# Kernel optimization log

Measured on AMD Instinct MI355X. Metric: run time of the kernel, lower is better.

The kernel has to match this reference:

```python
"""One layer of a conditioned hybrid decoder trunk (post-norm, DeepNorm residual scaling).

Layer = [half-step SwiGLU FFN] -> [parallel token mixing: multi-scale causal pooling branch ||
sliding-window GQA-with-sinks branch, merged by per-channel sigmoid gates] -> [half-step SwiGLU FFN].
Each sub-layer: u = x * (1 + scale_c) + shift_c ; x <- LayerNorm(alpha * x + w * (1 + gate_c) * f(u)),
with w = 1/2 for the two macaron FFNs and w = 1 for the token-mixing sub-layer.

Inputs:  x (BATCH, SEQ, D_MODEL) float32, c (BATCH, D_MODEL) float32, per-layer weights stacked on a
leading DEPTH axis.  Output: (BATCH, SEQ, D_MODEL).
"""
import jax, jax.numpy as jnp
from jax import lax
import numpy as np

D_MODEL = 2048
BATCH = 4
SEQ = 4096
DEPTH = 1

N_Q_HEADS = 16
N_KV_HEADS = 4
HEAD_DIM = 64
Q_GROUP = N_Q_HEADS // N_KV_HEADS
ATTN_WIDTH = N_Q_HEADS * HEAD_DIM
KV_WIDTH = N_KV_HEADS * HEAD_DIM
WINDOW = 128
BLOCK = 128
ROPE_THETA = 500000.0
ROT_DIM = HEAD_DIM // 4
POOL_WINDOWS = (2, 4, 8, 16)
N_POOL_GROUPS = len(POOL_WINDOWS)
POOL_WIDTH = D_MODEL // 2
POOL_GROUP = POOL_WIDTH // N_POOL_GROUPS
N_BRANCHES = 2
IN_SPLITS = (POOL_WIDTH, ATTN_WIDTH, KV_WIDTH, KV_WIDTH, D_MODEL, D_MODEL)
IN_WIDTH = sum(IN_SPLITS)
D_FF = 5504
N_SUBLAYERS = 3
LN_EPS = 1e-5
DN_ALPHA = (2 * DEPTH) ** 0.25
DN_BETA = (8 * DEPTH) ** -0.25


def layer_norm(x, g, b):
    xf = x.astype(jnp.float32)
    mu = jnp.mean(xf, axis=-1, keepdims=True)
    var = jnp.mean(jnp.square(xf - mu), axis=-1, keepdims=True)
    y = (xf - mu) * lax.rsqrt(var + LN_EPS)
    return (y * g.astype(jnp.float32) + b.astype(jnp.float32)).astype(x.dtype)


def modulate(x, shift, scale):
    return x * (1.0 + scale[:, None, :]) + shift[:, None, :]


def swiglu(u, w_gu, w_down):
    a, b = jnp.split(u @ w_gu, 2, axis=-1)
    return (jax.nn.silu(a) * b) @ w_down


def rope_partial(t, cos, sin):
    half = ROT_DIM // 2
    t1 = t[..., :half]
    t2 = t[..., half:ROT_DIM]
    c = cos[None, :, None, :].astype(t.dtype)
    s = sin[None, :, None, :].astype(t.dtype)
    return jnp.concatenate([t1 * c - t2 * s, t2 * c + t1 * s, t[..., ROT_DIM:]], axis=-1)


def pool_mixer(xp, w_pool, pool_scale):
    B, S, _ = xp.shape
    groups = xp.reshape(B, S, N_POOL_GROUPS, POOL_GROUP)
    t1 = jnp.arange(S) + 1
    outs = []
    for gi, w in enumerate(POOL_WINDOWS):
        xg = groups[:, :, gi, :].astype(jnp.float32)
        cs = jnp.cumsum(xg, axis=1)
        lag = jnp.pad(cs, ((0, 0), (w, 0), (0, 0)))[:, :S]
        count = jnp.minimum(t1, w).astype(jnp.float32)[None, :, None]
        outs.append((cs - lag) / count - xg)
    pooled = jnp.stack(outs, axis=2).astype(xp.dtype)
    mixed = jnp.einsum('bsgc,gcd->bsgd', pooled, w_pool)
    return mixed.reshape(B, S, POOL_WIDTH) * pool_scale


def sliding_window_attention(q, k, v, sinks):
    B, S = q.shape[0], q.shape[1]
    nb = S // BLOCK
    qb = q.reshape(B, nb, BLOCK, N_KV_HEADS, Q_GROUP, HEAD_DIM)

    def with_prev(t):
        tb = t.reshape(B, nb, BLOCK, N_KV_HEADS, HEAD_DIM)
        prev = jnp.pad(tb[:, :-1], ((0, 0), (1, 0), (0, 0), (0, 0), (0, 0)))
        return jnp.concatenate([prev, tb], axis=2)

    kw = with_prev(k)
    vw = with_prev(v)
    s = jnp.einsum('bnqhgd,bnkhd->bnhgqk', qb, kw,
                   preferred_element_type=jnp.float32) * (HEAD_DIM ** -0.5)
    qi = jnp.arange(BLOCK)[:, None]
    kj = jnp.arange(2 * BLOCK)[None, :]
    diff = qi - kj + BLOCK
    kpos = jnp.arange(nb)[:, None, None] * BLOCK - BLOCK + kj[None]
    valid = (diff >= 0)[None] & (diff < WINDOW)[None] & (kpos >= 0)
    s = jnp.where(valid[None, :, None, None], s, -1e30)
    sink = sinks.astype(jnp.float32).reshape(1, 1, N_KV_HEADS, Q_GROUP, 1, 1)
    m = jnp.maximum(jnp.max(s, axis=-1, keepdims=True), sink)
    p = jnp.exp(s - m)
    probs = p / (jnp.sum(p, axis=-1, keepdims=True) + jnp.exp(sink - m))
    o = jnp.einsum('bnhgqk,bnkhd->bnqhgd', probs.astype(v.dtype), vw)
    return o.reshape(B, S, ATTN_WIDTH)


def setup_inputs(seed: int = 0) -> dict:
    key = jax.random.key(seed)
    ks = jax.random.split(key, 24)
    f32 = jnp.float32
    L, D = DEPTH, D_MODEL

    def nrm(k, shape, std):
        return jax.random.normal(k, shape, f32) * std

    x = jax.random.normal(ks[0], (BATCH, SEQ, D), f32)
    c = jax.random.normal(ks[1], (BATCH, D), f32)
    w_ada = nrm(ks[2], (L, D, N_SUBLAYERS * 3 * D), 0.2 * D ** -0.5)
    b_ada = nrm(ks[3], (L, N_SUBLAYERS * 3 * D), 0.01)
    ln_g = 1.0 + nrm(ks[4], (L, N_SUBLAYERS, D), 0.05)
    ln_b = nrm(ks[5], (L, N_SUBLAYERS, D), 0.01)
    w_ffn1_in = nrm(ks[6], (L, D, 2 * D_FF), DN_BETA * D ** -0.5)
    w_ffn1_out = nrm(ks[7], (L, D_FF, D), DN_BETA * D_FF ** -0.5)
    w_in = jnp.concatenate([
        nrm(ks[8], (L, D, POOL_WIDTH), D ** -0.5),
        nrm(ks[9], (L, D, ATTN_WIDTH), D ** -0.5),
        nrm(ks[10], (L, D, KV_WIDTH), D ** -0.5),
        nrm(ks[11], (L, D, KV_WIDTH), DN_BETA * D ** -0.5),
        nrm(ks[12], (L, D, N_BRANCHES * D), D ** -0.5),
    ], axis=-1)
    b_in = nrm(ks[13], (L, IN_WIDTH), 0.01)
    w_pool = nrm(ks[14], (L, N_POOL_GROUPS, POOL_GROUP, POOL_GROUP), POOL_GROUP ** -0.5)
    pool_scale = 1.0 + nrm(ks[15], (L, POOL_WIDTH), 0.1)
    sinks = nrm(ks[16], (L, N_Q_HEADS), 0.5)
    w_branch_a = nrm(ks[17], (L, POOL_WIDTH, D), DN_BETA * POOL_WIDTH ** -0.5)
    w_branch_b = nrm(ks[18], (L, ATTN_WIDTH, D), DN_BETA * ATTN_WIDTH ** -0.5)
    w_out = nrm(ks[19], (L, D, D), DN_BETA * D ** -0.5)
    w_ffn2_in = nrm(ks[20], (L, D, 2 * D_FF), DN_BETA * D ** -0.5)
    w_ffn2_out = nrm(ks[21], (L, D_FF, D), DN_BETA * D_FF ** -0.5)
    return {"x": x, "c": c, "w_ada": w_ada, "b_ada": b_ada, "ln_g": ln_g, "ln_b": ln_b,
            "w_ffn1_in": w_ffn1_in, "w_ffn1_out": w_ffn1_out, "w_in": w_in, "b_in": b_in,
            "w_pool": w_pool, "pool_scale": pool_scale, "sinks": sinks,
            "w_branch_a": w_branch_a, "w_branch_b": w_branch_b, "w_out": w_out,
            "w_ffn2_in": w_ffn2_in, "w_ffn2_out": w_ffn2_out}


def reference(x, c, w_ada, b_ada, ln_g, ln_b, w_ffn1_in, w_ffn1_out, w_in, b_in, w_pool,
              pool_scale, sinks, w_branch_a, w_branch_b, w_out, w_ffn2_in, w_ffn2_out):
    B, S, D = x.shape
    pos = jnp.arange(S, dtype=jnp.float32)
    inv_freq = ROPE_THETA ** (-jnp.arange(0, ROT_DIM, 2, dtype=jnp.float32) / ROT_DIM)
    ang = pos[:, None] * inv_freq[None, :]
    cos, sin = jnp.cos(ang), jnp.sin(ang)
    split_at = list(np.cumsum(IN_SPLITS)[:-1])
    c_act = jax.nn.silu(c)

    for l in range(DEPTH):
        mod = (c_act @ w_ada[l] + b_ada[l]).reshape(B, N_SUBLAYERS, 3, D)

        u = modulate(x, mod[:, 0, 0], mod[:, 0, 1])
        y = swiglu(u, w_ffn1_in[l], w_ffn1_out[l])
        x = layer_norm(DN_ALPHA * x + 0.5 * (1.0 + mod[:, 0, 2])[:, None, :] * y,
                       ln_g[l, 0], ln_b[l, 0])

        u = modulate(x, mod[:, 1, 0], mod[:, 1, 1])
        h = u @ w_in[l] + b_in[l]
        xp, q, k, v, gl_a, gl_b = jnp.split(h, split_at, axis=-1)
        q = rope_partial(q.reshape(B, S, N_Q_HEADS, HEAD_DIM), cos, sin)
        k = rope_partial(k.reshape(B, S, N_KV_HEADS, HEAD_DIM), cos, sin)
        v = v.reshape(B, S, N_KV_HEADS, HEAD_DIM)
        y_a = pool_mixer(xp, w_pool[l], pool_scale[l]) @ w_branch_a[l]
        y_b = sliding_window_attention(q, k, v, sinks[l]) @ w_branch_b[l]
        merged = jax.nn.sigmoid(gl_a) * y_a + jax.nn.sigmoid(gl_b) * y_b
        y = merged @ w_out[l]
        x = layer_norm(DN_ALPHA * x + (1.0 + mod[:, 1, 2])[:, None, :] * y,
                       ln_g[l, 1], ln_b[l, 1])

        u = modulate(x, mod[:, 2, 0], mod[:, 2, 1])
        y = swiglu(u, w_ffn2_in[l], w_ffn2_out[l])
        x = layer_norm(DN_ALPHA * x + 0.5 * (1.0 + mod[:, 2, 2])[:, None, :] * y,
                       ln_g[l, 2], ln_b[l, 2])
    return x
```

## Files before the change

kernel.hip:

```cpp
#include <hip/hip_runtime.h>
#include <hip/hip_cooperative_groups.h>
#include <cstdio>
#include <cstdint>
#include <cmath>
namespace cg = cooperative_groups;
#ifndef MK_ONE_LAUNCH
#define MK_ONE_LAUNCH 1
#endif
namespace pg8 {
#define PG8_LAS __attribute__((address_space(3)))
typedef unsigned short bf16_t;
typedef short bf16x8 __attribute__((ext_vector_type(8)));
typedef float f32x4 __attribute__((ext_vector_type(4)));
typedef unsigned u32x4 __attribute__((ext_vector_type(4)));
constexpr int BM = 256, BK = 64, HALF = 128, HTB = HALF * BK * 2  , STAGE_BYTES = 8 * HTB, NXCD = 8, WGM = 8;

__host__ __device__ __forceinline__ int lds_byte(int r, int c) { const int st = (r >> 4) * 2 + (c >> 5), rr = r & 15, cc = c & 31, ob = rr * 64 + cc * 2; return st * 1024 + (ob ^ (((ob >> 9) & 1) << 5)); }
__host__ __device__ __forceinline__ void stage_rc(int b, int& R, int& C) { const int st = b / 1024, sb = b % 1024, swz = sb ^ (((sb >> 9) & 1) << 5); R = (st >> 1) * 16 + swz / 64; C = (st & 1) * 32 + (swz % 64) / 2; }
__host__ __device__ __forceinline__ int perm32(int rho) { const int n = rho >> 4, i = rho & 15; return 8 * (i >> 2) + 4 * n + (i & 3); }

struct Unit { int pm, pn; };
struct Gemm { const bf16_t* A; const bf16_t* Bt; int lda, ldb, K; size_t a_pn_bytes; };

struct StaticOrder {
    int nM, nN, nwg, G, c;
    __host__ __device__ void init(int M, int N, int G_, int c_) { nM = M / BM; nN = N / BM; nwg = nM * nN; G = G_; c = c_; }
    __host__ __device__ bool next(int i, Unit& u) const {
        const long L = (long)i * G + c; if (L >= nwg) return false;
        int wgid = (int)L; { const int q = nwg / NXCD, r = nwg % NXCD, xcd = wgid % NXCD, off = wgid / NXCD; wgid = (xcd < r ? xcd * (q + 1) : r * (q + 1) + (xcd - r) * q) + off; }
        const int nig = WGM * nN, gid = wgid / nig, fm = gid * WGM, gsz = (nM - fm) < WGM ? (nM - fm) : WGM;
        u.pm = fm + ((wgid % nig) % gsz); u.pn = (wgid % nig) / gsz; return true;
    }
    __device__ __forceinline__ void a_ready(const Unit&) const {}
    __device__ __forceinline__ void done(const Unit&) const {}
};


template <class Epi, class Sched, bool ALIGN_EPI = false, bool SP2 = false>
__device__ __forceinline__ void gemm_phase(PG8_LAS unsigned char* lds, const Gemm g, const Sched& S, const Epi& E) {
    const int tid = threadIdx.x, wid = __builtin_amdgcn_readfirstlane(tid >> 6), lane = tid & 63, wr = wid >> 2, wc = wid & 3, fr = lane & 15, fq = lane >> 4;
    const int K = g.K, nt = K / BK;
    unsigned voffA[2], voffB[2];
#pragma unroll
    for (int i = 0; i < 2; ++i) { int R, C; stage_rc(tid * 16 + i * 8192, R, C); const int Rb = Epi::PERM ? ((R & ~31) + perm32(R & 31)) : R;
        voffA[i] = (unsigned)(R * g.lda + C) * 2u; voffB[i] = (unsigned)(Rb * g.ldb + C) * 2u; }
    const size_t kstep = (size_t)(BK * 2);
    const size_t hstepA = (size_t)HALF * g.lda * 2, hstepB = (size_t)HALF * g.ldb * 2;
    const size_t tstepA = 2 * hstepA, tstepB = 2 * hstepB;
    const unsigned ldsw = (unsigned)wid * 1024u;
    const int aoff = lds_byte(wr * 64 + fr, fq * 8), boff = lds_byte(wc * 32 + fr, fq * 8);
#define PG8_SA(b, h) (((b) * 2 + (h)) * HTB)
#define PG8_SB(b, h) ((4 + (b) * 2 + (h)) * HTB)
#define PG8_STAGE(bufoff, gbase, voff) do { _Pragma("unroll") for (int _i = 0; _i < 2; ++_i) \
        __builtin_amdgcn_global_load_lds((const unsigned*)((const char*)(gbase) + (voff)[_i]), (PG8_LAS unsigned*)(lds + (bufoff) + ldsw + _i * 8192), 16, 0, 0); } while (0)
#define PG8_LDA(dst, b, h) do { _Pragma("unroll") for (int m = 0; m < 4; ++m) _Pragma("unroll") for (int k = 0; k < 2; ++k) dst[m][k] = *(const PG8_LAS bf16x8*)(lds + PG8_SA(b, h) + aoff + m * 2048 + k * 1024); } while (0)
#define PG8_LDB(dst, b, h) do { _Pragma("unroll") for (int n = 0; n < 2; ++n) _Pragma("unroll") for (int k = 0; k < 2; ++k) dst[n][k] = *(const PG8_LAS bf16x8*)(lds + PG8_SB(b, h) + boff + n * 2048 + k * 1024); } while (0)
#define PG8_MMA(ai, bj, At, Bt) do { __builtin_amdgcn_s_setprio(1); _Pragma("unroll") for (int m = 0; m < 4; ++m) _Pragma("unroll") for (int n = 0; n < 2; ++n) _Pragma("unroll") for (int k = 0; k < 2; ++k) \
        acc[ai][bj][m][n] = __builtin_amdgcn_mfma_f32_16x16x32_bf16(Bt[n][k], At[m][k], acc[ai][bj][m][n], 0, 0, 0); __builtin_amdgcn_s_setprio(0); } while (0)
#define PG8_WAIT_V(n) asm volatile("s_waitcnt vmcnt(" #n ")" ::: "memory")
#define PG8_WAIT_L(n) asm volatile("s_waitcnt lgkmcnt(" #n ")" ::: "memory")
#define PG8_BAR __builtin_amdgcn_s_barrier()
#define PG8_SCHED __builtin_amdgcn_sched_barrier(0)
    Unit cur, nxt; int ui = 0;
    if (!S.next(0, cur)) return;
    f32x4 acc[2][2][4][2];
#pragma unroll
    for (int a = 0; a < 2; ++a)
#pragma unroll
        for (int b = 0; b < 2; ++b)
#pragma unroll
            for (int m = 0; m < 4; ++m)
#pragma unroll
                for (int n = 0; n < 2; ++n) acc[a][b][m][n] = (f32x4){0.f, 0.f, 0.f, 0.f};
    bf16x8 At[4][2], B0[2][2], B1[2][2];
    const char* cA = (const char*)g.A + (size_t)cur.pm * tstepA + (size_t)cur.pn * g.a_pn_bytes; const char* cB = (const char*)g.Bt + (size_t)cur.pn * tstepB;
    S.a_ready(cur);
    if constexpr (SP2) {
        PG8_STAGE(PG8_SB(0, 0), cB, voffB); PG8_STAGE(PG8_SB(0, 1), cB + hstepB, voffB); PG8_STAGE(PG8_SA(0, 0), cA, voffA); PG8_STAGE(PG8_SA(0, 1), cA + hstepA, voffA);
        if (wr == 1) PG8_BAR;
        PG8_WAIT_V(2); PG8_BAR;
        PG8_STAGE(PG8_SB(1, 0), cB + kstep, voffB); PG8_STAGE(PG8_SA(1, 0), cA + kstep, voffA); PG8_STAGE(PG8_SB(1, 1), cB + hstepB + kstep, voffB);
        PG8_WAIT_V(6); PG8_BAR;
    } else {
        PG8_STAGE(PG8_SB(0, 0), cB, voffB); PG8_STAGE(PG8_SA(0, 0), cA, voffA); PG8_STAGE(PG8_SB(0, 1), cB + hstepB, voffB); PG8_STAGE(PG8_SA(0, 1), cA + hstepA, voffA);
        if (wr == 1) PG8_BAR;
        PG8_WAIT_V(4); PG8_BAR;
        PG8_STAGE(PG8_SB(1, 0), cB + kstep, voffB); PG8_STAGE(PG8_SA(1, 0), cA + kstep, voffA); PG8_STAGE(PG8_SB(1, 1), cB + hstepB + kstep, voffB);
        PG8_WAIT_V(6); PG8_BAR;
    }
    for (;;) {
        const bool has_next = S.next(ui + 1, nxt);
        const char* nA = has_next ? (const char*)g.A + (size_t)nxt.pm * tstepA + (size_t)nxt.pn * g.a_pn_bytes : cA; const char* nB = has_next ? (const char*)g.Bt + (size_t)nxt.pn * tstepB : cB;
        for (int t = 0; t < nt; t += 2) {
            const bool last = (t == nt - 2);
            const char* a1 = cA + (size_t)(t + 1) * kstep;
            const char* a2 = last ? nA : cA + (size_t)(t + 2) * kstep; const char* b2 = last ? nB : cB + (size_t)(t + 2) * kstep;
            const char* a3 = a2 + kstep; const char* b3 = b2 + kstep;
            if (last && has_next) S.a_ready(nxt);
            if constexpr (SP2) {
            PG8_LDB(B0, 0, 0); PG8_LDB(B1, 0, 1); PG8_SCHED; PG8_LDA(At, 0, 0); PG8_STAGE(PG8_SA(1, 1), a1 + hstepA, voffA);
            PG8_WAIT_V(8); PG8_WAIT_L(0); PG8_BAR; PG8_MMA(0, 0, At, B0); PG8_MMA(0, 1, At, B1); PG8_BAR; PG8_SCHED;
            PG8_LDA(At, 0, 1); PG8_STAGE(PG8_SB(0, 0), b2, voffB); PG8_STAGE(PG8_SB(0, 1), b2 + hstepB, voffB); PG8_STAGE(PG8_SA(0, 0), a2, voffA);
            PG8_WAIT_V(8); PG8_WAIT_L(0); PG8_BAR; PG8_MMA(1, 0, At, B0); PG8_MMA(1, 1, At, B1); PG8_BAR; PG8_SCHED;
            PG8_LDB(B0, 1, 0); PG8_LDB(B1, 1, 1); PG8_SCHED; PG8_LDA(At, 1, 0); PG8_STAGE(PG8_SA(0, 1), a2 + hstepA, voffA);
            PG8_WAIT_V(8); PG8_WAIT_L(0); PG8_BAR; PG8_MMA(0, 0, At, B0); PG8_MMA(0, 1, At, B1); PG8_BAR; PG8_SCHED;
            PG8_LDA(At, 1, 1); PG8_STAGE(PG8_SB(1, 0), b3, voffB); PG8_STAGE(PG8_SB(1, 1), b3 + hstepB, voffB); PG8_STAGE(PG8_SA(1, 0), a3, voffA);
            PG8_WAIT_V(8); PG8_WAIT_L(0); PG8_BAR; PG8_MMA(1, 0, At, B0); PG8_MMA(1, 1, At, B1); PG8_BAR; PG8_SCHED;
            } else {
            PG8_LDB(B0, 0, 0); PG8_SCHED; PG8_LDA(At, 0, 0); PG8_STAGE(PG8_SA(1, 1), a1 + hstepA, voffA);
            PG8_WAIT_L(8); PG8_BAR; PG8_WAIT_L(0); PG8_MMA(0, 0, At, B0); PG8_BAR; PG8_SCHED;
            PG8_LDB(B1, 0, 1); PG8_STAGE(PG8_SB(0, 0), b2, voffB);
            PG8_BAR; PG8_WAIT_L(0); PG8_MMA(0, 1, At, B1); PG8_BAR;
            PG8_LDA(At, 0, 1); PG8_STAGE(PG8_SA(0, 0), a2, voffA);
            PG8_BAR; PG8_WAIT_L(0); PG8_MMA(1, 0, At, B0); PG8_BAR; PG8_SCHED;
            PG8_STAGE(PG8_SB(0, 1), b2 + hstepB, voffB);
            PG8_WAIT_V(6); PG8_BAR; PG8_MMA(1, 1, At, B1); PG8_BAR;
            PG8_LDB(B0, 1, 0); PG8_SCHED; PG8_LDA(At, 1, 0); PG8_STAGE(PG8_SA(0, 1), a2 + hstepA, voffA);
            PG8_WAIT_L(8); PG8_BAR; PG8_WAIT_L(0); PG8_MMA(0, 0, At, B0); PG8_BAR; PG8_SCHED;
            PG8_LDB(B1, 1, 1); PG8_STAGE(PG8_SB(1, 0), b3, voffB);
            PG8_BAR; PG8_WAIT_L(0); PG8_MMA(0, 1, At, B1); PG8_BAR;
            PG8_LDA(At, 1, 1); PG8_STAGE(PG8_SA(1, 0), a3, voffA);
            PG8_BAR; PG8_WAIT_L(0); PG8_MMA(1, 0, At, B0); PG8_BAR; PG8_SCHED;
            PG8_STAGE(PG8_SB(1, 1), b3 + hstepB, voffB);
            PG8_WAIT_V(6); PG8_BAR; PG8_MMA(1, 1, At, B1); PG8_BAR;
            }
        }
        if constexpr (ALIGN_EPI) { if (wr == 0) PG8_BAR; }
        if constexpr (!Epi::AFTER_DRAIN) { E(acc, cur, wr, wc, fr, fq); S.done(cur); }
        if (!has_next) break;
#pragma unroll
        for (int a = 0; a < 2; ++a)
#pragma unroll
            for (int b = 0; b < 2; ++b)
#pragma unroll
                for (int m = 0; m < 4; ++m)
#pragma unroll
                    for (int n = 0; n < 2; ++n) acc[a][b][m][n] = (f32x4){0.f, 0.f, 0.f, 0.f};
        cur = nxt; cA = nA; cB = nB; ++ui;
        if constexpr (ALIGN_EPI) { if (wr == 1) PG8_BAR; }
    }
    PG8_WAIT_V(0);
    if constexpr (!ALIGN_EPI) { if (wr == 0) PG8_BAR; }
    PG8_BAR;
    if constexpr (Epi::AFTER_DRAIN) { E.fused(acc, cur, wr, wc, fr, fq, lds, wid, lane); S.done(cur); }
#undef PG8_SA
#undef PG8_SB
#undef PG8_STAGE
#undef PG8_LDA
#undef PG8_LDB
#undef PG8_MMA
#undef PG8_WAIT_V
#undef PG8_WAIT_L
#undef PG8_BAR
#undef PG8_SCHED
}
}

namespace mk {
using pg8::bf16_t; using pg8::f32x4; using pg8::u32x4; using pg8::bf16x8; using pg8::Unit;
#define LAS __attribute__((address_space(3)))
typedef float f32x16 __attribute__((ext_vector_type(16)));
typedef short s16x4 __attribute__((ext_vector_type(4)));
typedef unsigned u32x2 __attribute__((ext_vector_type(2)));
typedef __bf16 bf16x2_t __attribute__((ext_vector_type(2)));
typedef float f32x2_t __attribute__((ext_vector_type(2)));

constexpr int D = 2048, BATCH = 4, SEQ = 4096, M = BATCH * SEQ, DFF = 5504, NGU = 2 * DFF, INW = 6656, PW = 1024, AW = 1024, KVW = 256, NMOD = 9 * D;
constexpr float ALPHA = 1.189207115002721f;
constexpr float LN_EPS = 1e-5f, LOG2E = 1.4426950408889634f;
constexpr int NWAVES = 8, NTHREADS = 512;
constexpr int LDS_BYTES = 147456;

constexpr size_t MiB = 1u << 20;
constexpr size_t WS_MOD = 0;
constexpr size_t WS_ROPE = 512 * 1024;
constexpr size_t WS_WGU1 = 2 * MiB;
constexpr size_t WS_WD1 = WS_WGU1 + 43 * MiB;
constexpr size_t WS_WGU2 = WS_WD1 + 22 * MiB;
constexpr size_t WS_WD2 = WS_WGU2 + 43 * MiB;
constexpr size_t WS_WIN = WS_WD2 + 22 * MiB;
constexpr size_t WS_WP = WS_WIN + 26 * MiB;
constexpr size_t WS_WA = WS_WP + 1 * MiB;
constexpr size_t WS_WB = WS_WA + 4 * MiB;
constexpr size_t WS_WO = WS_WB + 4 * MiB;
constexpr size_t WS_U = WS_WO + 8 * MiB;
constexpr size_t WS_BIG = WS_U + 64 * MiB;
constexpr size_t WS_XP = WS_BIG, WS_Q = WS_XP + 32 * MiB, WS_K = WS_Q + 32 * MiB, WS_V = WS_K + 8 * MiB, WS_POOLED = WS_V + 8 * MiB, WS_MIXED = WS_POOLED + 32 * MiB, WS_O = WS_MIXED + 32 * MiB;
constexpr size_t WS_SGA = WS_BIG + 176 * MiB;
constexpr size_t WS_SGB = WS_SGA + 64 * MiB;
constexpr size_t WS_END = WS_SGB + 64 * MiB;
static_assert(WS_O + 32 * MiB <= WS_SGA && (size_t)M * DFF * 2 <= 176 * MiB && (size_t)D * DFF * 2 <= 22 * MiB, "ws map");

__device__ __forceinline__ unsigned pk_bf16(float lo, float hi) { f32x2_t v = {lo, hi}; bf16x2_t b = __builtin_convertvector(v, bf16x2_t); return __builtin_bit_cast(unsigned, b); }
__device__ __forceinline__ float bf_lo(unsigned w) { return __builtin_bit_cast(float, w << 16); }
__device__ __forceinline__ float bf_hi(unsigned w) { return __builtin_bit_cast(float, w & 0xffff0000u); }
__device__ __forceinline__ float sigmoid_f(float a) { return __builtin_amdgcn_rcpf(1.0f + __builtin_amdgcn_exp2f(-LOG2E * a)); }
__device__ __forceinline__ float silu_f(float a) { return a * sigmoid_f(a); }
__device__ __forceinline__ u32x4 pk8(const f32x4 v0, const f32x4 v1) { u32x4 w; w.x = pk_bf16(v0[0], v0[1]); w.y = pk_bf16(v0[2], v0[3]); w.z = pk_bf16(v1[0], v1[1]); w.w = pk_bf16(v1[2], v1[3]); return w; }

struct EpiSwiglu {
    static constexpr bool PERM = true, AFTER_DRAIN = false;
    bf16_t* H;
    __device__ __forceinline__ void operator()(const f32x4 (&acc)[2][2][4][2], const Unit& u, int wr, int wc, int fr, int fq) const {
        const int row0 = u.pm * 256 + wr * 64 + fr, col0 = u.pn * 128 + wc * 32 + 8 * fq;
#pragma unroll
        for (int ai = 0; ai < 2; ++ai)
#pragma unroll
            for (int m = 0; m < 4; ++m) { bf16_t* rowp = H + (size_t)(row0 + ai * 128 + m * 16) * DFF + col0;
                f32x4 h0, h1;
#pragma unroll
                for (int e = 0; e < 4; ++e) { h0[e] = silu_f(acc[ai][0][m][0][e]) * acc[ai][1][m][0][e]; h1[e] = silu_f(acc[ai][0][m][1][e]) * acc[ai][1][m][1][e]; }
                *(u32x4*)rowp = pk8(h0, h1); }
    }
};
struct EpiResid {
    static constexpr bool PERM = false, AFTER_DRAIN = false;
    const float* xin; float* zout; const float* gate; float w;
    __device__ __forceinline__ void operator()(const f32x4 (&acc)[2][2][4][2], const Unit& u, int wr, int wc, int fr, int fq) const {
        const int row0 = u.pm * 256 + wr * 64 + fr, col0 = u.pn * 256 + wc * 32 + 4 * fq;
        const float* gp = gate + (size_t)(u.pm >> 4) * NMOD + col0;
        f32x4 gv[2][2];
#pragma unroll
        for (int bj = 0; bj < 2; ++bj)
#pragma unroll
            for (int n = 0; n < 2; ++n) gv[bj][n] = (*(const f32x4*)(gp + bj * 128 + n * 16) + 1.0f) * w;
#pragma unroll
        for (int ai = 0; ai < 2; ++ai)
#pragma unroll
            for (int m = 0; m < 4; ++m) { const size_t off = (size_t)(row0 + ai * 128 + m * 16) * D + col0;
#pragma unroll
                for (int bj = 0; bj < 2; ++bj)
#pragma unroll
                    for (int n = 0; n < 2; ++n) { const f32x4 xv = *(const f32x4*)(xin + off + bj * 128 + n * 16);
                        *(f32x4*)(zout + off + bj * 128 + n * 16) = xv * ALPHA + gv[bj][n] * acc[ai][bj][m][n]; }
                asm volatile("" ::: "memory"); }
    }
};
struct EpiInProj {
    static constexpr bool PERM = true, AFTER_DRAIN = false;
    const float* bias; const float* rope; bf16_t *XP, *Q, *Kb, *Vb, *SGA, *SGB;
    __device__ __forceinline__ void operator()(const f32x4 (&acc)[2][2][4][2], const Unit& u, int wr, int wc, int fr, int fq) const {
        const int pn = u.pn; bf16_t* base; int ld, colt, mode; float sc = 1.f;
        if (pn < 4) { base = XP; ld = PW; colt = pn * 256; mode = 0; }
        else if (pn < 8) { base = Q; ld = AW; colt = (pn - 4) * 256; mode = 1; sc = 0.125f; }
        else if (pn == 8) { base = Kb; ld = KVW; colt = 0; mode = 1; }
        else if (pn == 9) { base = Vb; ld = KVW; colt = 0; mode = 0; }
        else if (pn < 18) { base = SGA; ld = D; colt = (pn - 10) * 256; mode = 2; }
        else { base = SGB; ld = D; colt = (pn - 18) * 256; mode = 2; }
        const int row0 = u.pm * 256 + wr * 64 + fr, col0 = colt + wc * 32 + 8 * fq, bcol0 = pn * 256 + wc * 32 + 8 * fq;
        f32x4 bv[2][2];
#pragma unroll
        for (int bj = 0; bj < 2; ++bj)
#pragma unroll
            for (int n = 0; n < 2; ++n) bv[bj][n] = *(const f32x4*)(bias + bcol0 + bj * 128 + 4 * n);
        const bool dorope = (mode == 1) && ((wc & 1) == 0);
        const float sg = (fq == 0) ? -1.f : 1.f;
#pragma unroll
        for (int ai = 0; ai < 2; ++ai)
#pragma unroll
            for (int m = 0; m < 4; ++m) { const int row = row0 + ai * 128 + m * 16;
                f32x4 c0 = {1.f, 1.f, 1.f, 1.f}, c1 = c0, s0 = {0.f, 0.f, 0.f, 0.f}, s1 = s0;
                if (dorope && fq < 2) { const float* rp = rope + (size_t)(row & (SEQ - 1)) * 16; c0 = *(const f32x4*)rp; c1 = *(const f32x4*)(rp + 4); s0 = *(const f32x4*)(rp + 8) * sg; s1 = *(const f32x4*)(rp + 12) * sg; }
#pragma unroll
                for (int bj = 0; bj < 2; ++bj) { f32x4 v0 = acc[ai][bj][m][0] + bv[bj][0], v1 = acc[ai][bj][m][1] + bv[bj][1];
                    if (dorope) { f32x4 p0, p1;
#pragma unroll
                        for (int e = 0; e < 4; ++e) { p0[e] = __shfl_xor(v0[e], 16); p1[e] = __shfl_xor(v1[e], 16); }
                        v0 = v0 * c0 + p0 * s0; v1 = v1 * c1 + p1 * s1; }
                    if (mode == 2) {
#pragma unroll
                        for (int e = 0; e < 4; ++e) { v0[e] = sigmoid_f(v0[e]); v1[e] = sigmoid_f(v1[e]); } }
                    v0 = v0 * sc; v1 = v1 * sc;
                    *(u32x4*)(base + (size_t)row * ld + col0 + bj * 128) = pk8(v0, v1); } }
    }
};
struct EpiPool {
    static constexpr bool PERM = true, AFTER_DRAIN = false;
    bf16_t* O; const float* scale;
    __device__ __forceinline__ void operator()(const f32x4 (&acc)[2][2][4][2], const Unit& u, int wr, int wc, int fr, int fq) const {
        const int row0 = u.pm * 256 + wr * 64 + fr, col0 = u.pn * 256 + wc * 32 + 8 * fq;
        f32x4 sv[2][2];
#pragma unroll
        for (int bj = 0; bj < 2; ++bj)
#pragma unroll
            for (int n = 0; n < 2; ++n) sv[bj][n] = *(const f32x4*)(scale + col0 + bj * 128 + 4 * n);
#pragma unroll
        for (int ai = 0; ai < 2; ++ai)
#pragma unroll
            for (int m = 0; m < 4; ++m) { bf16_t* rowp = O + (size_t)(row0 + ai * 128 + m * 16) * PW + col0;
#pragma unroll
                for (int bj = 0; bj < 2; ++bj) *(u32x4*)(rowp + bj * 128) = pk8(acc[ai][bj][m][0] * sv[bj][0], acc[ai][bj][m][1] * sv[bj][1]); }
    }
};
template <int MODE> struct EpiGate {
    static constexpr bool PERM = true, AFTER_DRAIN = false;
    bf16_t* G; const bf16_t* YA; bf16_t* OUT;
    __device__ __forceinline__ void operator()(const f32x4 (&acc)[2][2][4][2], const Unit& u, int wr, int wc, int fr, int fq) const {
        const int row0 = u.pm * 256 + wr * 64 + fr, col0 = u.pn * 256 + wc * 32 + 8 * fq;
#pragma unroll
        for (int ai = 0; ai < 2; ++ai)
#pragma unroll
            for (int m = 0; m < 4; ++m) { const size_t off = (size_t)(row0 + ai * 128 + m * 16) * D + col0;
#pragma unroll
                for (int bj = 0; bj < 2; ++bj) { const u32x4 gw = *(const u32x4*)(G + off + bj * 128);
                    f32x4 v0 = {bf_lo(gw.x), bf_hi(gw.x), bf_lo(gw.y), bf_hi(gw.y)}, v1 = {bf_lo(gw.z), bf_hi(gw.z), bf_lo(gw.w), bf_hi(gw.w)};
                    v0 = v0 * acc[ai][bj][m][0]; v1 = v1 * acc[ai][bj][m][1];
                    if (MODE == 1) { const u32x4 yw = *(const u32x4*)(YA + off + bj * 128);
                        v0 += (f32x4){bf_lo(yw.x), bf_hi(yw.x), bf_lo(yw.y), bf_hi(yw.y)}; v1 += (f32x4){bf_lo(yw.z), bf_hi(yw.z), bf_lo(yw.w), bf_hi(yw.w)};
                        *(u32x4*)(OUT + off + bj * 128) = pk8(v0, v1); }
                    else *(u32x4*)(G + off + bj * 128) = pk8(v0, v1); }
                asm volatile("" ::: "memory"); }
    }
};

#define MFMA32(a, b, c) __builtin_amdgcn_mfma_f32_32x32x16_bf16((a), (b), (c), 0, 0, 0)
constexpr int KS_PITCH = 144, VT_PITCH = 260  , ATT_VT_OFF = 256 * KS_PITCH;
__device__ __forceinline__ void attn_phase(LAS unsigned char* lds, const bf16_t* Q, const bf16_t* Kb, const bf16_t* Vb, bf16_t* O, const float* sinks, int G, int bid) {
    const int tid = threadIdx.x, lane = tid & 63, wid = __builtin_amdgcn_readfirstlane(tid >> 6), r = lane & 31, h = lane >> 5;
    LAS unsigned char* Ks = lds;
    LAS bf16_t* Vt = (LAS bf16_t*)(lds + ATT_VT_OFF);
    const int rg = wid & 3, hp = wid >> 2;
    for (int item = bid; item < BATCH * 4 * 32; item += G) {
        const int qblk = item & 31, kvh = (item >> 5) & 3, b = item >> 7;
        const long tokbase = (long)b * SEQ + qblk * 128 - 128;
#pragma unroll
        for (int i = 0; i < 4; ++i) { const int cid = tid + 512 * i;
            { const int key = cid >> 3, part = cid & 7; u32x4 v = {0u, 0u, 0u, 0u};
              if (qblk > 0 || key >= 128) v = *(const u32x4*)(Kb + (size_t)(tokbase + key) * KVW + kvh * 64 + part * 8);
              *(LAS u32x4*)(Ks + key * KS_PITCH + part * 16) = v; }
            { const int key = cid & 255, part = cid >> 8; u32x4 v = {0u, 0u, 0u, 0u};
              if (qblk > 0 || key >= 128) v = *(const u32x4*)(Vb + (size_t)(tokbase + key) * KVW + kvh * 64 + part * 8);
              LAS bf16_t* vp = Vt + (part * 8) * VT_PITCH + key;
              vp[0 * VT_PITCH] = (bf16_t)(v.x & 0xffffu); vp[1 * VT_PITCH] = (bf16_t)(v.x >> 16); vp[2 * VT_PITCH] = (bf16_t)(v.y & 0xffffu); vp[3 * VT_PITCH] = (bf16_t)(v.y >> 16);
              vp[4 * VT_PITCH] = (bf16_t)(v.z & 0xffffu); vp[5 * VT_PITCH] = (bf16_t)(v.z >> 16); vp[6 * VT_PITCH] = (bf16_t)(v.w & 0xffffu); vp[7 * VT_PITCH] = (bf16_t)(v.w >> 16); }
        }
        __syncthreads();
#pragma unroll 1
        for (int hh = 0; hh < 2; ++hh) {
            const int qh = kvh * 4 + hp * 2 + hh;
            const size_t tok = (size_t)b * SEQ + qblk * 128 + 32 * rg + r;
            const float sink = sinks[qh];
            bf16x8 qf[4];
#pragma unroll
            for (int s = 0; s < 4; ++s) qf[s] = *(const bf16x8*)(Q + tok * AW + qh * 64 + 16 * s + 8 * h);
            f32x16 S[5];
            float mx = -1e30f;
#pragma unroll
            for (int t = 0; t < 5; ++t) {
                f32x16 a;
#pragma unroll
                for (int i = 0; i < 16; ++i) a[i] = 0.f;
                const LAS unsigned char* kp = Ks + (32 * (rg + t) + r) * KS_PITCH + 16 * h;
#pragma unroll
                for (int s = 0; s < 4; ++s) a = MFMA32(*(const LAS bf16x8*)(kp + 32 * s), qf[s], a);
                const bool dead = (qblk == 0) && (rg + t < 4);
#pragma unroll
                for (int i = 0; i < 16; ++i) { const int cr = (i & 3) + 8 * (i >> 2) + 4 * h;
                    bool valid = !dead; if (t == 0) valid = valid && (cr > r); if (t == 4) valid = valid && (cr <= r);
                    const float sv = valid ? a[i] : -1e30f; a[i] = sv; mx = fmaxf(mx, sv); }
                S[t] = a; __builtin_amdgcn_sched_barrier(0);
            }
            mx = fmaxf(mx, __shfl_xor(mx, 32)); mx = fmaxf(mx, sink);
            float sum = 0.f; const float mxl = mx * LOG2E;
#pragma unroll
            for (int t = 0; t < 5; ++t)
#pragma unroll
                for (int i = 0; i < 16; ++i) { const float p = __builtin_amdgcn_exp2f(S[t][i] * LOG2E - mxl); S[t][i] = p; sum += p; }
            sum += __shfl_xor(sum, 32); sum += __builtin_amdgcn_exp2f(sink * LOG2E - mxl);
            const float inv = 1.0f / sum;
            f32x16 o0, o1;
#pragma unroll
            for (int i = 0; i < 16; ++i) { o0[i] = 0.f; o1[i] = 0.f; }
#pragma unroll
            for (int t = 0; t < 5; ++t)
#pragma unroll
                for (int s2 = 0; s2 < 2; ++s2) {
                    u32x4 pw; pw.x = pk_bf16(S[t][8 * s2 + 0], S[t][8 * s2 + 1]); pw.y = pk_bf16(S[t][8 * s2 + 2], S[t][8 * s2 + 3]); pw.z = pk_bf16(S[t][8 * s2 + 4], S[t][8 * s2 + 5]); pw.w = pk_bf16(S[t][8 * s2 + 6], S[t][8 * s2 + 7]);
                    const bf16x8 pf = __builtin_bit_cast(bf16x8, pw);
                    const LAS bf16_t* vp = Vt + r * VT_PITCH + 32 * (rg + t) + 16 * s2 + 4 * h;
                    const s16x4 a0 = *(const LAS s16x4*)vp, a1 = *(const LAS s16x4*)(vp + 8), b0 = *(const LAS s16x4*)(vp + 32 * VT_PITCH), b1 = *(const LAS s16x4*)(vp + 32 * VT_PITCH + 8);
                    o0 = MFMA32(__builtin_shufflevector(a0, a1, 0, 1, 2, 3, 4, 5, 6, 7), pf, o0);
                    o1 = MFMA32(__builtin_shufflevector(b0, b1, 0, 1, 2, 3, 4, 5, 6, 7), pf, o1);
                    __builtin_amdgcn_sched_barrier(0);
                }
            bf16_t* op = O + tok * AW + qh * 64 + 4 * h;
#pragma unroll
            for (int g = 0; g < 4; ++g) {
                u32x2 w0, w1; w0.x = pk_bf16(o0[4 * g] * inv, o0[4 * g + 1] * inv); w0.y = pk_bf16(o0[4 * g + 2] * inv, o0[4 * g + 3] * inv);
                w1.x = pk_bf16(o1[4 * g] * inv, o1[4 * g + 1] * inv); w1.y = pk_bf16(o1[4 * g + 2] * inv, o1[4 * g + 3] * inv);
                *(u32x2*)(op + 8 * g) = w0; *(u32x2*)(op + 32 + 8 * g) = w1; }
        }
        __syncthreads();
    }
}

__device__ __forceinline__ void pool_phase(const bf16_t* XP, bf16_t* P, int gw, int NGW, int lane) {
    for (int it = gw; it < 2 * M; it += NGW) {
        const int row = it >> 1, c0 = (it & 1) * 512 + lane * 8, g = c0 >> 8, w = 2 << g, pos = row & (SEQ - 1);
        const int cnt = (pos + 1 < w) ? pos + 1 : w;
        const bf16_t* src = XP + (size_t)row * PW + c0;
        float a[8];
#pragma unroll
        for (int e = 0; e < 8; ++e) a[e] = 0.f;
        const u32x4 x0 = *(const u32x4*)src;
        for (int j = 1; j < cnt; ++j) { const u32x4 v = *(const u32x4*)(src - (size_t)j * PW);
            a[0] += bf_lo(v.x); a[1] += bf_hi(v.x); a[2] += bf_lo(v.y); a[3] += bf_hi(v.y); a[4] += bf_lo(v.z); a[5] += bf_hi(v.z); a[6] += bf_lo(v.w); a[7] += bf_hi(v.w); }
        const float xs[8] = {bf_lo(x0.x), bf_hi(x0.x), bf_lo(x0.y), bf_hi(x0.y), bf_lo(x0.z), bf_hi(x0.z), bf_lo(x0.w), bf_hi(x0.w)};
        const float ic = 1.0f / (float)cnt; float o[8];
#pragma unroll
        for (int e = 0; e < 8; ++e) o[e] = (a[e] + xs[e]) * ic - xs[e];
        u32x4 ow; ow.x = pk_bf16(o[0], o[1]); ow.y = pk_bf16(o[2], o[3]); ow.z = pk_bf16(o[4], o[5]); ow.w = pk_bf16(o[6], o[7]);
        *(u32x4*)(P + (size_t)row * PW + c0) = ow;
    }
}

__device__ __forceinline__ float wave_sum(float v) {
#pragma unroll
    for (int o = 1; o < 64; o <<= 1) v += __shfl_xor(v, o);
    return v;
}
template <int MODE> __device__ __forceinline__ void row_phase(const float* xin, float* xout, bf16_t* U, const float* lng, const float* lnb, const float* shift, const float* scale, int gw, int NGW, int lane) {
    for (int row = gw; row < M; row += NGW) {
        const f32x4* xr = (const f32x4*)(xin + (size_t)row * D) + lane;
        f32x4 v[8];
#pragma unroll
        for (int j = 0; j < 8; ++j) v[j] = xr[64 * j];
        if (MODE != 0) {
            float s = 0.f;
#pragma unroll
            for (int j = 0; j < 8; ++j) s += (v[j][0] + v[j][1]) + (v[j][2] + v[j][3]);
            const float mean = wave_sum(s) * (1.0f / D); float s2 = 0.f;
#pragma unroll
            for (int j = 0; j < 8; ++j) { v[j] = v[j] - mean; s2 += (v[j][0] * v[j][0] + v[j][1] * v[j][1]) + (v[j][2] * v[j][2] + v[j][3] * v[j][3]); }
            const float rstd = 1.0f / sqrtf(wave_sum(s2) * (1.0f / D) + LN_EPS);
            f32x4* xo = (f32x4*)(xout + (size_t)row * D) + lane;
#pragma unroll
            for (int j = 0; j < 8; ++j) { const f32x4 gg = *((const f32x4*)lng + lane + 64 * j), bb = *((const f32x4*)lnb + lane + 64 * j); v[j] = v[j] * rstd * gg + bb; xo[64 * j] = v[j]; }
        }
        if (MODE != 2) {
            const int b = row >> 12;
            const f32x4* sh = (const f32x4*)(shift + (size_t)b * NMOD) + lane; const f32x4* sc = (const f32x4*)(scale + (size_t)b * NMOD) + lane;
            u32x2* uo = (u32x2*)(U + (size_t)row * D) + lane;
#pragma unroll
            for (int j = 0; j < 8; ++j) { const f32x4 t = v[j] * (sc[64 * j] + 1.0f) + sh[64 * j]; u32x2 w; w.x = pk_bf16(t[0], t[1]); w.y = pk_bf16(t[2], t[3]); uo[64 * j] = w; }
        }
    }
}

__device__ __forceinline__ void transpose_item(const float* W, int K, int N, bf16_t* WT, int k0, int n0, int drow0, LAS float* scr, int lane) {
#pragma unroll 8
    for (int i = 0; i < 32; ++i) { const int kk = 2 * i + (lane >> 5); scr[kk * 33 + (lane & 31)] = W[(size_t)(k0 + kk) * N + n0 + (lane & 31)]; }
    asm volatile("s_waitcnt lgkmcnt(0)" ::: "memory");
    const int c = lane & 7;
#pragma unroll
    for (int j = 0; j < 4; ++j) { const int n = (lane >> 3) + 8 * j; const LAS float* s = scr + (8 * c) * 33 + n;
        u32x4 o; o.x = pk_bf16(s[0 * 33], s[1 * 33]); o.y = pk_bf16(s[2 * 33], s[3 * 33]); o.z = pk_bf16(s[4 * 33], s[5 * 33]); o.w = pk_bf16(s[6 * 33], s[7 * 33]);
        *(u32x4*)(WT + (size_t)(drow0 + n) * K + k0 + 8 * c) = o; }
    asm volatile("s_waitcnt lgkmcnt(0)" ::: "memory");
}
__device__ __forceinline__ void transpose_plain(const float* W, int K, int N, bf16_t* WT, int item, LAS float* scr, int lane) {
    const int nblk = N / 32, kb = item / nblk, nb = item % nblk; transpose_item(W, K, N, WT, 64 * kb, 32 * nb, 32 * nb, scr, lane);
}
__device__ __forceinline__ void transpose_gu(const float* W, bf16_t* WT, int item, LAS float* scr, int lane) {
    const int nblk = NGU / 32, kb = item / nblk, nb = item % nblk, n0 = 32 * nb, bj = n0 / DFF, rem = n0 - bj * DFF, pn = rem >> 7, i0 = rem & 127;
    transpose_item(W, D, NGU, WT, 64 * kb, n0, 256 * pn + 128 * bj + i0, scr, lane);
}

struct Args { const float* in[18]; float* out; unsigned char* ws; float inv_freq[8]; int ph_lo, ph_hi; };
constexpr int N_PHASES = 14;

__global__ void __launch_bounds__(NTHREADS, 2) fwd_kernel(Args args) {
    extern __shared__ __attribute__((aligned(16))) unsigned char lds_raw[];
    LAS unsigned char* lds = (LAS unsigned char*)lds_raw;
    const int tid = threadIdx.x, lane = tid & 63, wave = __builtin_amdgcn_readfirstlane(tid >> 6);
    const int G = gridDim.x, bid = blockIdx.x;
    const int gw = bid * NWAVES + wave, NGW = G * NWAVES;
#define x (args.in[0])
#define c (args.in[1])
#define w_ada (args.in[2])
#define b_ada (args.in[3])
#define ln_g (args.in[4])
#define ln_b (args.in[5])
#define w_ffn1_in (args.in[6])
#define w_ffn1_out (args.in[7])
#define w_in (args.in[8])
#define b_in (args.in[9])
#define w_pool (args.in[10])
#define pool_scale (args.in[11])
#define sinks (args.in[12])
#define w_branch_a (args.in[13])
#define w_branch_b (args.in[14])
#define w_out (args.in[15])
#define w_ffn2_in (args.in[16])
#define w_ffn2_out (args.in[17])
#define out (args.out)
#define WSP(T, off) ((T*)(args.ws + (off)))
#define MOD WSP(float, WS_MOD)
#define ROPE WSP(float, WS_ROPE)
#define WGU1 WSP(bf16_t, WS_WGU1)
#define WD1 WSP(bf16_t, WS_WD1)
#define WGU2 WSP(bf16_t, WS_WGU2)
#define WD2 WSP(bf16_t, WS_WD2)
#define WIN WSP(bf16_t, WS_WIN)
#define WP WSP(bf16_t, WS_WP)
#define WA WSP(bf16_t, WS_WA)
#define WB WSP(bf16_t, WS_WB)
#define WO WSP(bf16_t, WS_WO)
#define U WSP(bf16_t, WS_U)
#define MERGED WSP(bf16_t, WS_U)
#define H WSP(bf16_t, WS_BIG)
#define XP WSP(bf16_t, WS_XP)
#define Q WSP(bf16_t, WS_Q)
#define KB WSP(bf16_t, WS_K)
#define VB WSP(bf16_t, WS_V)
#define POOLED WSP(bf16_t, WS_POOLED)
#define MIXED WSP(bf16_t, WS_MIXED)
#define OB WSP(bf16_t, WS_O)
#define SGA WSP(bf16_t, WS_SGA)
#define SGB WSP(bf16_t, WS_SGB)
    const int lo = args.ph_lo, hi = args.ph_hi;
#ifndef MK_PHASES
#define MK_PHASES 0x3fff
#endif
#define IN(k) (((MK_PHASES >> (k)) & 1) && lo <= (k) && (k) < hi)
#if MK_ONE_LAUNCH
#define SEAM(k) do { if (IN(k) && IN((k) + 1)) cg::this_grid().sync(); } while (0)
#else
#define SEAM(k) do { } while (0)
#endif
#define GEMM(EPI, g, S, E) pg8::gemm_phase<EPI, pg8::StaticOrder, true, true>(lds, g, S, E)

    if (IN(0)) {
        LAS float* cact = (LAS float*)lds;
        LAS float* red = (LAS float*)(lds + 32768);
        for (int i = tid; i < BATCH * D; i += NTHREADS) cact[i] = silu_f(c[i]);
        __syncthreads();
        for (int item = bid; item < 256; item += G) {
            const int col0 = item * 72, rsub = lane / 18, cl = lane - rsub * 18;
            f32x4 a0 = {0.f, 0.f, 0.f, 0.f}, a1 = a0, a2 = a0, a3 = a0;
            if (lane < 54) {
                const float* wp = w_ada + col0 + 4 * cl;
#pragma unroll 8
                for (int k = wave * 256 + rsub; k < wave * 256 + 256; k += 3) { const f32x4 wv = *(const f32x4*)(wp + (size_t)k * NMOD);
                    a0 += wv * cact[k]; a1 += wv * cact[D + k]; a2 += wv * cact[2 * D + k]; a3 += wv * cact[3 * D + k]; }
                LAS float* rp = red + ((wave * 3 + rsub) * 4) * 72 + 4 * cl;
                *(LAS f32x4*)(rp) = a0; *(LAS f32x4*)(rp + 72) = a1; *(LAS f32x4*)(rp + 144) = a2; *(LAS f32x4*)(rp + 216) = a3;
            }
            __syncthreads();
            if (tid < 288) { const int b = tid / 72, cc = tid - b * 72; float s = b_ada[col0 + cc];
                for (int p = 0; p < 24; ++p) s += red[(p * 4 + b) * 72 + cc];
                MOD[(size_t)b * NMOD + col0 + cc] = s; }
            __syncthreads();
        }
        for (int i = bid * NTHREADS + tid; i < SEQ * 8; i += G * NTHREADS) { const int pos = i >> 3, j = i & 7; const float ang = (float)pos * args.inv_freq[j];
            ROPE[pos * 16 + j] = cosf(ang); ROPE[pos * 16 + 8 + j] = sinf(ang); }
        __syncthreads();
        LAS float* scr = (LAS float*)(lds + wave * 16384);
        constexpr int I_GU = (D / 64) * (NGU / 32), I_DN = (DFF / 64) * (D / 32), I_IN = (D / 64) * (INW / 32), I_P = 4 * 8, I_BR = (1024 / 64) * (D / 32), I_O = (D / 64) * (D / 32);
        constexpr int NITEMS = 2 * I_GU + 2 * I_DN + I_IN + 4 * I_P + 2 * I_BR + I_O;
        for (int it = gw; it < NITEMS; it += NGW) {
            int r = it;
            if (r < I_GU) { transpose_gu(w_ffn1_in, WGU1, r, scr, lane); continue; } r -= I_GU;
            if (r < I_DN) { transpose_plain(w_ffn1_out, DFF, D, WD1, r, scr, lane); continue; } r -= I_DN;
            if (r < I_IN) { transpose_plain(w_in, D, INW, WIN, r, scr, lane); continue; } r -= I_IN;
            if (r < 4 * I_P) { const int g = r / I_P; transpose_plain(w_pool + (size_t)g * 65536, 256, 256, WP + (size_t)g * 65536, r - g * I_P, scr, lane); continue; } r -= 4 * I_P;
            if (r < I_BR) { transpose_plain(w_branch_a, 1024, D, WA, r, scr, lane); continue; } r -= I_BR;
            if (r < I_BR) { transpose_plain(w_branch_b, 1024, D, WB, r, scr, lane); continue; } r -= I_BR;
            if (r < I_O) { transpose_plain(w_out, D, D, WO, r, scr, lane); continue; } r -= I_O;
            if (r < I_GU) { transpose_gu(w_ffn2_in, WGU2, r, scr, lane); continue; } r -= I_GU;
            transpose_plain(w_ffn2_out, DFF, D, WD2, r, scr, lane);
        }
        __syncthreads();
    }
    SEAM(0);
    if (IN(1)) row_phase<0>(x, nullptr, U, nullptr, nullptr, MOD + 0 * D, MOD + 1 * D, gw, NGW, lane);
    SEAM(1);
    if (IN(2)) { pg8::Gemm g{U, WGU1, D, D, D, 0}; pg8::StaticOrder S; S.init(M, NGU, G, bid); EpiSwiglu E{H}; GEMM(EpiSwiglu, g, S, E); }
    SEAM(2);
    if (IN(3)) { pg8::Gemm g{H, WD1, DFF, DFF, DFF, 0}; pg8::StaticOrder S; S.init(M, D, G, bid); EpiResid E{x, out, MOD + 2 * D, 0.5f}; GEMM(EpiResid, g, S, E); }
    SEAM(3);
    if (IN(4)) row_phase<1>(out, out, U, ln_g, ln_b, MOD + 3 * D, MOD + 4 * D, gw, NGW, lane);
    SEAM(4);
    if (IN(5)) { pg8::Gemm g{U, WIN, D, D, D, 0}; pg8::StaticOrder S; S.init(M, INW, G, bid); EpiInProj E{b_in, ROPE, XP, Q, KB, VB, SGA, SGB}; GEMM(EpiInProj, g, S, E); }
    SEAM(5);
    if (IN(6)) { attn_phase(lds, Q, KB, VB, OB, sinks, G, bid); pool_phase(XP, POOLED, gw, NGW, lane); }
    SEAM(6);
    if (IN(7)) { int kp = 256; asm volatile("" : "+s"(kp)); pg8::Gemm g{POOLED, WP, PW, 256, kp, 512}; pg8::StaticOrder S; S.init(M, PW, G, bid); EpiPool E{MIXED, pool_scale}; GEMM(EpiPool, g, S, E); }
    SEAM(7);
    if (IN(8)) {
        { pg8::Gemm g{MIXED, WA, PW, PW, PW, 0}; pg8::StaticOrder S; S.init(M, D, G, bid); EpiGate<0> E{SGA, nullptr, nullptr}; GEMM(EpiGate<0>, g, S, E); }
        { pg8::Gemm g{OB, WB, AW, AW, AW, 0}; pg8::StaticOrder S; S.init(M, D, G, bid); EpiGate<1> E{SGB, SGA, MERGED}; GEMM(EpiGate<1>, g, S, E); }
    }
    SEAM(8);
    if (IN(9)) { pg8::Gemm g{MERGED, WO, D, D, D, 0}; pg8::StaticOrder S; S.init(M, D, G, bid); EpiResid E{out, out, MOD + 5 * D, 1.0f}; GEMM(EpiResid, g, S, E); }
    SEAM(9);
    if (IN(10)) row_phase<1>(out, out, U, ln_g + D, ln_b + D, MOD + 6 * D, MOD + 7 * D, gw, NGW, lane);
    SEAM(10);
    if (IN(11)) { pg8::Gemm g{U, WGU2, D, D, D, 0}; pg8::StaticOrder S; S.init(M, NGU, G, bid); EpiSwiglu E{H}; GEMM(EpiSwiglu, g, S, E); }
    SEAM(11);
    if (IN(12)) { pg8::Gemm g{H, WD2, DFF, DFF, DFF, 0}; pg8::StaticOrder S; S.init(M, D, G, bid); EpiResid E{out, out, MOD + 8 * D, 0.5f}; GEMM(EpiResid, g, S, E); }
    SEAM(12);
    if (IN(13)) row_phase<2>(out, out, nullptr, ln_g + 2 * D, ln_b + 2 * D, nullptr, nullptr, gw, NGW, lane);
#undef IN
#undef SEAM
#undef GEMM
#undef x
#undef c
#undef w_ada
#undef b_ada
#undef ln_g
#undef ln_b
#undef w_ffn1_in
#undef w_ffn1_out
#undef w_in
#undef b_in
#undef w_pool
#undef pool_scale
#undef sinks
#undef w_branch_a
#undef w_branch_b
#undef w_out
#undef w_ffn2_in
#undef w_ffn2_out
#undef out
#undef WSP
#undef MOD
#undef ROPE
#undef WGU1
#undef WD1
#undef WGU2
#undef WD2
#undef WIN
#undef WP
#undef WA
#undef WB
#undef WO
#undef U
#undef MERGED
#undef H
#undef XP
#undef Q
#undef KB
#undef VB
#undef POOLED
#undef MIXED
#undef OB
#undef SGA
#undef SGB
}
}

extern "C" void kernel_launch(void* const* d_in, const int* in_sizes, int n_in, void* d_out, int out_size, void* d_ws, size_t ws_size, hipStream_t stream) {
    using namespace mk;
    static int grid = 0;
    if (grid == 0) {
        if (n_in != 18 || in_sizes[0] != M * D || out_size != M * D || ws_size < WS_END) { fprintf(stderr, "kernel_launch: unexpected shapes (n_in %d, in0 %d, out %d, ws %zu < %zu)\n", n_in, n_in > 0 ? in_sizes[0] : -1, out_size, ws_size, (size_t)WS_END); grid = -1; return; }
        int dev = 0, cus = 0, per_cu = 0;
        if (hipGetDevice(&dev) != hipSuccess || hipDeviceGetAttribute(&cus, hipDeviceAttributeMultiprocessorCount, dev) != hipSuccess) { grid = -1; return; }
        if (hipFuncSetAttribute((const void*)fwd_kernel, hipFuncAttributeMaxDynamicSharedMemorySize, LDS_BYTES) != hipSuccess) { fprintf(stderr, "kernel_launch: hipFuncSetAttribute failed\n"); grid = -1; return; }
        if (hipOccupancyMaxActiveBlocksPerMultiprocessor(&per_cu, (const void*)fwd_kernel, NTHREADS, LDS_BYTES) != hipSuccess || per_cu < 1) { fprintf(stderr, "kernel_launch: occupancy query says %d\n", per_cu); per_cu = 1; }
        (void)hipGetLastError();
        grid = cus * per_cu;
    }
    if (grid < 0) return;
    Args a{};
    for (int i = 0; i < 18; ++i) a.in[i] = (const float*)d_in[i];
    a.out = (float*)d_out; a.ws = (unsigned char*)d_ws;
    for (int j = 0; j < 8; ++j) a.inv_freq[j] = (float)pow(500000.0, -(double)j / 8.0);
#if MK_ONE_LAUNCH
    a.ph_lo = 0; a.ph_hi = N_PHASES;
    void* kargs[] = {&a};
    hipError_t e = hipLaunchCooperativeKernel((const void*)fwd_kernel, dim3(grid), dim3(NTHREADS), kargs, LDS_BYTES, stream);
    if (e != hipSuccess) fprintf(stderr, "kernel_launch: cooperative launch failed: %s (grid %d)\n", hipGetErrorString(e), grid);
#else
    for (int p = 0; p < N_PHASES; ++p) { a.ph_lo = p; a.ph_hi = p + 1; hipLaunchKernelGGL(fwd_kernel, dim3(grid), dim3(NTHREADS), LDS_BYTES, stream, a); }
#endif
}
```

Before: 3.313 ms.

## Replace cooperative grid sync with hierarchical per-XCD atomic barrier

Replaces cg::this_grid().sync() between phases with a custom two-level barrier. Blocks first sync within their XCD using per-XCD counters, then one leader per XCD syncs at a global counter, and the release fans back out through a per-XCD generation word. This is meant to cut cross-die atomic traffic and the latency of the roughly 13 grid-wide barriers. It adds a memset before launch, spin loops with timeout escapes that could silently break correctness if they fire, and relies on the hardware XCC id register.

```diff
diff --git a/kernel.hip b/kernel.hip
--- a/kernel.hip
+++ b/kernel.hip
@@ -173,6 +173,7 @@
 
 constexpr size_t MiB = 1u << 20;
 constexpr size_t WS_MOD = 0;
+constexpr size_t WS_BAR = 384 * 1024, WS_BAR_BYTES = 16384;
 constexpr size_t WS_ROPE = 512 * 1024;
 constexpr size_t WS_WGU1 = 2 * MiB;
 constexpr size_t WS_WD1 = WS_WGU1 + 43 * MiB;
@@ -464,6 +465,75 @@
 __device__ __forceinline__ void transpose_gu(const float* W, bf16_t* WT, int item, LAS float* scr, int lane) {
     const int nblk = NGU / 32, kb = item / nblk, nb = item % nblk, n0 = 32 * nb, bj = n0 / DFF, rem = n0 - bj * DFF, pn = rem >> 7, i0 = rem & 127;
     transpose_item(W, D, NGU, WT, 64 * kb, n0, 256 * pn + 128 * bj + i0, scr, lane);
+}
+
+#define RLX_AGENT __ATOMIC_RELAXED, __HIP_MEMORY_SCOPE_AGENT
+#define XB_TMO      128
+#define XB_XCNT(j)  (256  + 64 * (j))
+#define XB_XSUB(j)  (1280 + 64 * (j))
+#define XB_XGEN(j)  (2304 + 64 * (j))
+#define XB_TOP      3328
+#define XB_TOPGEN   3392
+#define XCD_BAR_WORDS 3456
+#define XB_SPIN_CAP (1u << 18)
+
+__device__ __forceinline__ unsigned xb_ld(unsigned* p)              { return __hip_atomic_load(p, __ATOMIC_RELAXED, __HIP_MEMORY_SCOPE_AGENT); }
+__device__ __forceinline__ unsigned xb_add(unsigned* p, unsigned v) { return __hip_atomic_fetch_add(p, v, __ATOMIC_RELAXED, __HIP_MEMORY_SCOPE_AGENT); }
+__device__ __forceinline__ unsigned xb_xcc_id() { return (unsigned)__builtin_amdgcn_s_getreg((3 << 11) | 20) & 0xFu; }
+#define XB_SPIN(cond, bar) do { unsigned _sp = 0; while (cond) { __builtin_amdgcn_s_sleep(1); \
+    if ((++_sp & 255u) == 0u) { if (xb_ld(&(bar)[XB_TMO])) break; if (_sp > XB_SPIN_CAP) { atomicAdd(&(bar)[XB_TMO], 1u); break; } } } } while (0)
+
+struct XcdBarrier {
+    unsigned* bar; unsigned x;
+    volatile LAS unsigned* st;
+};
+
+__device__ __forceinline__ XcdBarrier xcd_barrier_post(unsigned* bar, volatile LAS unsigned* st) {
+    XcdBarrier b; b.bar = bar; b.x = xb_xcc_id(); b.st = st;
+    if (threadIdx.x == 0) (void)xb_add(&bar[XB_XCNT(b.x)], 1u);
+    return b;
+}
+__device__ __forceinline__ void xcd_barrier_complete(unsigned* bar, unsigned x, unsigned& nloc, unsigned& nx) {
+    const unsigned G = gridDim.x * gridDim.y * gridDim.z;
+    unsigned sum, cnt, mine, sp = 0u;
+    for (;;) {
+        sum = 0u; cnt = 0u; mine = 0u;
+#pragma unroll
+        for (unsigned j = 0; j < 16; ++j) { const unsigned c = xb_ld(&bar[XB_XCNT(j)]); sum += c; cnt += (c > 0u) ? 1u : 0u; mine = (j == x) ? c : mine; }
+        if (sum == G) break;
+        __builtin_amdgcn_s_sleep(1);
+        if ((++sp & 255u) == 0u) { if (xb_ld(&bar[XB_TMO])) break; if (sp > XB_SPIN_CAP) { atomicAdd(&bar[XB_TMO], 1u); break; } }
+    }
+    nloc = mine > 0u ? mine : 1u; nx = cnt > 0u ? cnt : 1u;
+}
+
+__device__ __forceinline__ void xcd_barrier(const XcdBarrier& b) {
+    asm volatile("s_waitcnt vmcnt(0)" ::: "memory");
+    __syncthreads();
+    if (threadIdx.x == 0) {
+        unsigned* bar = b.bar;
+        __builtin_amdgcn_s_waitcnt(0);
+        unsigned nloc = b.st[0], nx = b.st[1];
+        if (nloc == 0u) { xcd_barrier_complete(bar, b.x, nloc, nx); b.st[0] = nloc; b.st[1] = nx; }
+        const unsigned old = xb_add(&bar[XB_XSUB(b.x)], 1u);
+        const unsigned gen = old / nloc;
+        if (old + 1u == (gen + 1u) * nloc) {
+            __builtin_amdgcn_fence(__ATOMIC_RELEASE, "agent");
+            asm volatile("s_waitcnt vmcnt(0)" ::: "memory");
+            const unsigned og = xb_add(&bar[XB_TOP], 1u);
+            const unsigned tg = og / nx;
+            if (og + 1u == (tg + 1u) * nx) xb_add(&bar[XB_TOPGEN], 1u);
+            else XB_SPIN(xb_ld(&bar[XB_TOPGEN]) == tg, bar);
+            __builtin_amdgcn_fence(__ATOMIC_ACQUIRE, "agent");
+            xb_add(&bar[XB_XGEN(b.x)], 1u);
+            asm volatile("s_waitcnt vmcnt(0)" ::: "memory");
+        } else {
+            XB_SPIN(xb_ld(&bar[XB_XGEN(b.x)]) == gen, bar);
+            __builtin_amdgcn_fence(__ATOMIC_ACQUIRE, "agent");
+            asm volatile("s_waitcnt vmcnt(0)" ::: "memory");
+        }
+    }
+    __syncthreads();
 }
 
 struct Args { const float* in[18]; float* out; unsigned char* ws; float inv_freq[8]; int ph_lo, ph_hi; };
@@ -519,12 +589,19 @@
 #define SGA WSP(bf16_t, WS_SGA)
 #define SGB WSP(bf16_t, WS_SGB)
     const int lo = args.ph_lo, hi = args.ph_hi;
+#if MK_ONE_LAUNCH
+    volatile LAS unsigned* MISC = (volatile LAS unsigned*)(lds + 131072 + 320);
+    if (tid < 32) MISC[tid] = 0u;
+    __syncthreads();
+    XcdBarrier bar = xcd_barrier_post((unsigned*)(args.ws + WS_BAR), MISC + 8);
+    if (hi > 1000) cg::this_grid().sync();
+#endif
 #ifndef MK_PHASES
 #define MK_PHASES 0x3fff
 #endif
 #define IN(k) (((MK_PHASES >> (k)) & 1) && lo <= (k) && (k) < hi)
 #if MK_ONE_LAUNCH
-#define SEAM(k) do { if (IN(k) && IN((k) + 1)) cg::this_grid().sync(); } while (0)
+#define SEAM(k) do { if (IN(k) && IN((k) + 1)) xcd_barrier(bar); } while (0)
 #else
 #define SEAM(k) do { } while (0)
 #endif
@@ -669,6 +746,7 @@
     for (int j = 0; j < 8; ++j) a.inv_freq[j] = (float)pow(500000.0, -(double)j / 8.0);
 #if MK_ONE_LAUNCH
     a.ph_lo = 0; a.ph_hi = N_PHASES;
+    if (hipMemsetAsync((char*)d_ws + WS_BAR, 0, WS_BAR_BYTES, stream) != hipSuccess) { fprintf(stderr, "kernel_launch: memset of the barrier words failed\n"); return; }
     void* kargs[] = {&a};
     hipError_t e = hipLaunchCooperativeKernel((const void*)fwd_kernel, dim3(grid), dim3(NTHREADS), kargs, LDS_BYTES, stream);
     if (e != hipSuccess) fprintf(stderr, "kernel_launch: cooperative launch failed: %s (grid %d)\n", hipGetErrorString(e), grid);
```

Measured after the change: 3.022 ms. 1.1x faster.
